# Kernel optimization log

Measured on AMD Instinct MI355X. Metric: run time of the kernel, lower is better.

The kernel has to match this reference:

```python
import math
import jax, jax.numpy as jnp
from jax import lax
import numpy as np

D_MODEL = 1024
BATCH = 2
SEQ = 16384
DEPTH = 2

A_HEADS = 4
A_QK_DIM = 64
A_V_DIM = 2 * A_QK_DIM
B_HEADS = 4
B_DIM = 128
CONV_K = 4
CHUNK = 64
C_HEADS = 8
C_HEAD_DIM = 64
C_Q_LORA = 256
C_KV_LORA = 128
IDX_HEADS = 8
IDX_DIM = 64
INDEX_TOPK = 256
N_BRANCH = 3
D_FF = 4 * D_MODEL
Q_BLOCK = 128
DN_ALPHA = (2 * DEPTH) ** 0.25
DN_BETA = (8 * DEPTH) ** -0.25
NORM_EPS = 1e-6

A_QK_COLS = A_HEADS * 2 * A_QK_DIM
A_V_COLS = A_HEADS * A_V_DIM
B_COLS = B_HEADS * B_DIM
C_OUT = C_HEADS * C_HEAD_DIM
SPLIT_SIZES = (A_QK_COLS, A_QK_COLS, A_V_COLS,
               B_COLS, B_COLS, B_COLS, B_COLS, B_HEADS, B_HEADS,
               C_Q_LORA, C_KV_LORA, IDX_DIM, IDX_HEADS,
               N_BRANCH * D_MODEL)
SPLIT_POINTS = tuple(int(v) for v in np.cumsum(SPLIT_SIZES)[:-1])
IN_COLS = int(sum(SPLIT_SIZES))


def layer_norm(x, g, b):
    xf = x.astype(jnp.float32)
    mu = jnp.mean(xf, -1, keepdims=True)
    var = jnp.mean(jnp.square(xf - mu), -1, keepdims=True)
    return ((xf - mu) * lax.rsqrt(var + NORM_EPS) * g + b).astype(x.dtype)


def rms_norm(x, g):
    xf = x.astype(jnp.float32)
    y = xf * lax.rsqrt(jnp.mean(xf * xf, -1, keepdims=True) + NORM_EPS)
    return (y * g).astype(x.dtype)


def l2_norm(x):
    xf = x.astype(jnp.float32)
    return (xf * lax.rsqrt(jnp.sum(xf * xf, -1, keepdims=True) + NORM_EPS)).astype(x.dtype)


def causal_depthwise_conv(x, w):
    k = w.shape[0]
    return lax.conv_general_dilated(x, w[:, None, :].astype(x.dtype), window_strides=(1,),
                                    padding=[(k - 1, 0)], dimension_numbers=('NWC', 'WIO', 'NWC'),
                                    feature_group_count=x.shape[-1])


def to_blocks(z, nb):
    return z.reshape(z.shape[0], nb, Q_BLOCK, *z.shape[2:]).swapaxes(0, 1)


def diff_attention(q, k, v, lam, subln_g, lam_init):
    bsz, t, h = q.shape[:3]
    nb = t // Q_BLOCK
    scale = A_QK_DIM ** -0.5
    key_pos = jnp.arange(t)

    def block(args):
        qi, start = args
        s = jnp.einsum('bqhcd,bshcd->bhcqs', qi, k).astype(jnp.float32) * scale
        qpos = start + jnp.arange(Q_BLOCK)
        s = jnp.where(key_pos[None, :] <= qpos[:, None], s, -jnp.inf)
        p = jax.nn.softmax(s, axis=-1)
        a = p[:, :, 0] - lam * p[:, :, 1]
        return jnp.einsum('bhqs,bshd->bqhd', a.astype(v.dtype), v)

    o = lax.map(block, (to_blocks(q, nb), jnp.arange(nb) * Q_BLOCK))
    o = o.swapaxes(0, 1).reshape(bsz, t, h, v.shape[-1])
    o = rms_norm(o, subln_g) * (1.0 - lam_init)
    return o.reshape(bsz, t, h * v.shape[-1])


def gated_delta_rule(q, k, v, g, beta):
    bsz, t, h, dk = q.shape
    dv = v.shape[-1]
    n = t // CHUNK
    f32 = jnp.float32

    def chunks(z):
        z = z.astype(f32).reshape(bsz, n, CHUNK, h, *z.shape[3:])
        return jnp.moveaxis(z, 3, 1)

    q, k, v, g, beta = (chunks(z) for z in (q, k, v, g, beta))
    q = q * dk ** -0.5
    g = jnp.cumsum(g, axis=-1)
    idx = jnp.arange(CHUNK)
    lower_incl = idx[:, None] >= idx[None, :]
    strict_lower = idx[:, None] > idx[None, :]
    diff = g[..., :, None] - g[..., None, :]
    decay = jnp.where(lower_incl, jnp.exp(jnp.where(lower_incl, diff, 0.0)), 0.0)
    k_beta = k * beta[..., None]
    low = jnp.where(strict_lower, jnp.einsum('bhncd,bhnsd->bhncs', k_beta, k) * decay, 0.0)
    rhs = jnp.concatenate([v * beta[..., None], k_beta * jnp.exp(g)[..., None]], axis=-1)
    sol = lax.linalg.triangular_solve(low + jnp.eye(CHUNK, dtype=f32), rhs,
                                      left_side=True, lower=True, unit_diagonal=True)
    u, w = sol[..., :dv], sol[..., dv:]
    attn_intra = jnp.einsum('bhncd,bhnsd->bhncs', q, k) * decay
    q_dec = q * jnp.exp(g)[..., None]
    k_dec = k * jnp.exp(g[..., -1:] - g)[..., None]
    g_last = jnp.exp(g[..., -1])

    def step(S, xs):
        q_i, k_i, u_i, w_i, a_i, gl_i = xs
        v_new = u_i - jnp.einsum('bhcd,bhde->bhce', w_i, S)
        o = jnp.einsum('bhcd,bhde->bhce', q_i, S) + jnp.einsum('bhcs,bhse->bhce', a_i, v_new)
        S = S * gl_i[..., None, None] + jnp.einsum('bhcd,bhce->bhde', k_i, v_new)
        return S, o

    xs = tuple(jnp.moveaxis(z, 2, 0) for z in (q_dec, k_dec, u, w, attn_intra, g_last))
    _, o = lax.scan(step, jnp.zeros((bsz, h, dk, dv), f32), xs)
    return jnp.transpose(o, (1, 0, 3, 2, 4)).reshape(bsz, t, h, dv)


def gated_deltanet(q, k, v, z, a, b, conv_w, a_log, dt_bias, norm_g):
    bsz, t, _ = q.shape
    qkv = jax.nn.silu(causal_depthwise_conv(jnp.concatenate([q, k, v], axis=-1), conv_w))
    q, k, v = jnp.split(qkv, 3, axis=-1)
    heads = lambda y: y.reshape(bsz, t, B_HEADS, B_DIM)
    q, k, v = l2_norm(heads(q)), l2_norm(heads(k)), heads(v)
    g = -jnp.exp(a_log.astype(jnp.float32)) * jax.nn.softplus(a.astype(jnp.float32) + dt_bias.astype(jnp.float32))
    beta = jax.nn.sigmoid(b.astype(jnp.float32))
    o = gated_delta_rule(q, k, v, g, beta)
    o = rms_norm(o, norm_g) * jax.nn.silu(heads(z).astype(jnp.float32))
    return o.reshape(bsz, t, B_COLS).astype(z.dtype)


def dsa_attention(q_lat, kv_lat, k_idx, w_idx, q_norm_g, kv_norm_g, kidx_g, kidx_b,
                  w_uq, w_qidx, w_uk, w_uv):
    bsz, t, _ = q_lat.shape
    q_lat = rms_norm(q_lat, q_norm_g)
    c_kv = rms_norm(kv_lat, kv_norm_g)
    q = jnp.einsum('btr,rhd->bthd', q_lat, w_uq)
    q_abs = jnp.einsum('bthd,rhd->bthr', q, w_uk)
    q_idx = jnp.einsum('btr,rhd->bthd', q_lat, w_qidx)
    k_idx = layer_norm(k_idx, kidx_g, kidx_b)
    w_idx = w_idx * (IDX_HEADS ** -0.5 * IDX_DIM ** -0.5)
    n_sel = min(INDEX_TOPK, t // 4)
    nb = t // Q_BLOCK
    key_pos = jnp.arange(t)
    scale = C_HEAD_DIM ** -0.5

    def block(args):
        qa, qi, wi, start = args
        qpos = start + jnp.arange(Q_BLOCK)
        s = jax.nn.relu(jnp.einsum('bqhd,bsd->bqhs', qi, k_idx).astype(jnp.float32))
        score = jnp.einsum('bqhs,bqh->bqs', s, wi.astype(jnp.float32))
        score = jnp.where(key_pos[None, :] <= qpos[:, None], score, -jnp.inf)
        _, sel = lax.top_k(score, n_sel)
        valid = sel <= qpos[None, :, None]
        c_sel = jax.vmap(lambda c, i: c[i])(c_kv, sel)
        logits = jnp.einsum('bqhr,bqkr->bqhk', qa, c_sel).astype(jnp.float32) * scale
        logits = jnp.where(valid[:, :, None, :], logits, -jnp.inf)
        p = jax.nn.softmax(logits, axis=-1).astype(c_sel.dtype)
        return jnp.einsum('bqhk,bqkr->bqhr', p, c_sel)

    o_lat = lax.map(block, (to_blocks(q_abs, nb), to_blocks(q_idx, nb), to_blocks(w_idx, nb),
                            jnp.arange(nb) * Q_BLOCK))
    o_lat = o_lat.swapaxes(0, 1).reshape(bsz, t, C_HEADS, C_KV_LORA)
    o = jnp.einsum('bthr,rhd->bthd', o_lat, w_uv)
    return o.reshape(bsz, t, C_OUT)


def setup_inputs(seed: int = 0) -> dict:
    key = jax.random.key(seed)
    ks = iter(jax.random.split(key, 40))
    nrm = lambda shape, s: jax.random.normal(next(ks), shape, jnp.float32) * s
    gain = lambda shape: 1.0 + nrm(shape, 0.02)
    dt = jnp.exp(jax.random.uniform(next(ks), (DEPTH, B_HEADS), jnp.float32,
                                    math.log(1e-3), math.log(1e-1)))
    return {
        'x': nrm((BATCH, SEQ, D_MODEL), 1.0),
        'w_in': nrm((DEPTH, D_MODEL, IN_COLS), D_MODEL ** -0.5),
        'b_gate': nrm((DEPTH, N_BRANCH * D_MODEL), 0.1),
        'a_lambda': nrm((DEPTH, 4, A_QK_DIM), 0.1),
        'a_subln_g': gain((DEPTH, A_V_DIM)),
        'b_conv_w': nrm((DEPTH, CONV_K, 3 * B_COLS), CONV_K ** -0.5),
        'b_a_log': jnp.log(jax.random.uniform(next(ks), (DEPTH, B_HEADS), jnp.float32, 1.0, 16.0)),
        'b_dt_bias': dt + jnp.log(-jnp.expm1(-dt)),
        'b_norm_g': gain((DEPTH, B_DIM)),
        'c_q_norm_g': gain((DEPTH, C_Q_LORA)),
        'c_kv_norm_g': gain((DEPTH, C_KV_LORA)),
        'c_kidx_g': gain((DEPTH, IDX_DIM)),
        'c_kidx_b': nrm((DEPTH, IDX_DIM), 0.02),
        'c_w_uq': nrm((DEPTH, C_Q_LORA, C_HEADS, C_HEAD_DIM), C_Q_LORA ** -0.5),
        'c_w_qidx': nrm((DEPTH, C_Q_LORA, IDX_HEADS, IDX_DIM), C_Q_LORA ** -0.5),
        'c_w_uk': nrm((DEPTH, C_KV_LORA, C_HEADS, C_HEAD_DIM), C_KV_LORA ** -0.5),
        'c_w_uv': nrm((DEPTH, C_KV_LORA, C_HEADS, C_HEAD_DIM), C_KV_LORA ** -0.5),
        'w_branch_a': nrm((DEPTH, A_V_COLS, D_MODEL), A_V_COLS ** -0.5),
        'w_branch_b': nrm((DEPTH, B_COLS, D_MODEL), B_COLS ** -0.5),
        'w_branch_c': nrm((DEPTH, C_OUT, D_MODEL), C_OUT ** -0.5),
        'w_o': nrm((DEPTH, D_MODEL, D_MODEL), D_MODEL ** -0.5 * DN_BETA),
        'ln1_g': gain((DEPTH, D_MODEL)),
        'ln1_b': nrm((DEPTH, D_MODEL), 0.02),
        'w_ff1': nrm((DEPTH, D_MODEL, D_FF), D_MODEL ** -0.5),
        'w_ff2': nrm((DEPTH, D_FF, D_MODEL), D_FF ** -0.5 * DN_BETA),
        'ln2_g': gain((DEPTH, D_MODEL)),
        'ln2_b': nrm((DEPTH, D_MODEL), 0.02),
    }


def reference(x, w_in, b_gate, a_lambda, a_subln_g, b_conv_w, b_a_log, b_dt_bias, b_norm_g,
              c_q_norm_g, c_kv_norm_g, c_kidx_g, c_kidx_b, c_w_uq, c_w_qidx, c_w_uk, c_w_uv,
              w_branch_a, w_branch_b, w_branch_c, w_o, ln1_g, ln1_b, w_ff1, w_ff2, ln2_g, ln2_b):
    bsz, t, _ = x.shape
    for l in range(DEPTH):
        lam_init = 0.8 - 0.6 * math.exp(-0.3 * l)
        lam_p = a_lambda[l].astype(jnp.float32)
        lam = jnp.exp(jnp.sum(lam_p[0] * lam_p[1])) - jnp.exp(jnp.sum(lam_p[2] * lam_p[3])) + lam_init

        proj = x @ w_in[l]
        (aq, ak, av, bq, bk, bv, bz, ba, bb,
         cq, ckv, cki, cwi, gates) = jnp.split(proj, SPLIT_POINTS, axis=-1)

        y_a = diff_attention(aq.reshape(bsz, t, A_HEADS, 2, A_QK_DIM),
                             ak.reshape(bsz, t, A_HEADS, 2, A_QK_DIM),
                             av.reshape(bsz, t, A_HEADS, A_V_DIM),
                             lam, a_subln_g[l], lam_init)
        y_b = gated_deltanet(bq, bk, bv, bz, ba, bb, b_conv_w[l], b_a_log[l], b_dt_bias[l], b_norm_g[l])
        y_c = dsa_attention(cq, ckv, cki, cwi, c_q_norm_g[l], c_kv_norm_g[l], c_kidx_g[l], c_kidx_b[l],
                            c_w_uq[l], c_w_uqidx[l] if False else c_w_qidx[l], c_w_uk[l], c_w_uv[l])

        g = jax.nn.sigmoid(gates + b_gate[l]).reshape(bsz, t, N_BRANCH, D_MODEL)
        merged = (g[:, :, 0] * (y_a @ w_branch_a[l])
                  + g[:, :, 1] * (y_b @ w_branch_b[l])
                  + g[:, :, 2] * (y_c @ w_branch_c[l]))
        x = layer_norm(DN_ALPHA * x + merged @ w_o[l], ln1_g[l], ln1_b[l])

        hdn = jnp.square(jax.nn.relu(x @ w_ff1[l]))
        x = layer_norm(DN_ALPHA * x + hdn @ w_ff2[l], ln2_g[l], ln2_b[l])
    return x
```

## Files before the change

kernel.hip:

```cpp
#include <hip/hip_runtime.h>
#include <hip/hip_cooperative_groups.h>
#include <cstdio>
namespace cg = cooperative_groups;

#ifndef COOP
#define COOP 1
#endif
#ifndef REP0
#define REP0 1
#define REP1 1
#define REP2 1
#define REP3 1
#define REP4 1
#define REP5 1
#define REP6 1
#endif
#ifndef DUP_GDN
#define DUP_GDN 1
#endif
#ifndef DUP_DIFF
#define DUP_DIFF 1
#endif
#ifndef DUP_DSA1
#define DUP_DSA1 1
#endif
#ifndef DUP_DSA2
#define DUP_DSA2 1
#endif
#ifndef EN_A
#define EN_A 1
#endif
#ifndef EN_B
#define EN_B 1
#endif
#ifndef EN_C
#define EN_C 1
#endif

typedef unsigned short u16;
typedef unsigned int u32;
typedef unsigned long long u64;
using bf16x8 = __attribute__((ext_vector_type(8))) short;
using s16x4 = __attribute__((ext_vector_type(4))) short;
using f32x4 = __attribute__((ext_vector_type(4))) float;
using f32x16 = __attribute__((ext_vector_type(16))) float;
#define DI __device__ __forceinline__

constexpr int NT = 32768, T = 16384, PC = 4048;
constexpr int AQ = 0, AK = 512, AV = 1024, BQ = 1536, BK_ = 2048, BV = 2560, BZ = 3072, BA = 3584, BB = 3588,
              CQ = 3592, CKVc = 3848, CKI = 3976, CWI = 4040, GATES = 4048;
constexpr float EPS = 1e-6f;
constexpr float DN_ALPHA = 1.41421356237f;
constexpr int NTHR = 512;
constexpr int SMEM_BYTES = 153600 + 512;

constexpr size_t al256(size_t x) { return (x + 255) & ~(size_t)255; }
constexpr int LDX = 1088, LDH = 4160, LDQ = 1600;
constexpr int KP1024 = 1088, KP512 = 576, KP256 = 320, KP4096 = 4160;
constexpr size_t SZ_WIN = al256((size_t)7120 * KP1024 * 2), SZ_WQX = al256((size_t)1536 * KP256 * 2), SZ_WBR = al256((size_t)1024 * KP512 * 2),
                 SZ_WBRC = al256((size_t)1024 * KP1024 * 2), SZ_WO = al256((size_t)1024 * KP1024 * 2), SZ_WF1 = al256((size_t)4096 * KP1024 * 2), SZ_WF2 = al256((size_t)1024 * KP4096 * 2);
constexpr size_t O_WIN = 0, O_WQX = O_WIN + SZ_WIN, O_WBRA = O_WQX + SZ_WQX, O_WBRB = O_WBRA + SZ_WBR, O_WBRC = O_WBRB + SZ_WBR,
                 O_WO = O_WBRC + SZ_WBRC, O_WF1 = O_WO + SZ_WO, O_WF2 = O_WF1 + SZ_WF1, LAYER_W = O_WF2 + SZ_WF2;
constexpr size_t O_P = 2 * LAYER_W, O_XB = O_P + (size_t)NT * LDH * 2, O_M = O_XB + (size_t)NT * LDX * 2;
constexpr size_t O_KDT = O_M, O_ATT = O_KDT + 33554432, O_HALO = O_ATT + 16777216, O_KIDX = O_HALO + 4718592, O_CKV = O_KIDX + 4194304,
                 O_MEND = O_CKV + 8388608 + 4194304;
constexpr size_t O_WIDX = O_MEND, O_GL = O_WIDX + (size_t)NT * 8 * 4, O_LAM = O_GL + 8192, O_CNT = O_LAM + 256, WS_NEED = O_CNT + 256;
static_assert(O_MEND - O_M >= (size_t)NT * LDX * 2, "merged alias");

struct Params {
  const float *x, *w_in, *b_gate, *a_lambda, *a_subln_g, *b_conv_w, *b_a_log, *b_dt_bias, *b_norm_g,
      *c_q_norm_g, *c_kv_norm_g, *c_kidx_g, *c_kidx_b, *c_w_uq, *c_w_qidx, *c_w_uk, *c_w_uv,
      *w_branch_a, *w_branch_b, *w_branch_c, *w_o, *ln1_g, *ln1_b, *w_ff1, *w_ff2, *ln2_g, *ln2_b;
  float* out;
  char* ws;
  __device__ __forceinline__ u16* win(int l) const { return (u16*)(ws + l * LAYER_W + O_WIN); }
  __device__ __forceinline__ u16* wqx(int l) const { return (u16*)(ws + l * LAYER_W + O_WQX); }
  __device__ __forceinline__ u16* wbra(int l) const { return (u16*)(ws + l * LAYER_W + O_WBRA); }
  __device__ __forceinline__ u16* wbrb(int l) const { return (u16*)(ws + l * LAYER_W + O_WBRB); }
  __device__ __forceinline__ u16* wbrc(int l) const { return (u16*)(ws + l * LAYER_W + O_WBRC); }
  __device__ __forceinline__ u16* wo(int l) const { return (u16*)(ws + l * LAYER_W + O_WO); }
  __device__ __forceinline__ u16* wf1(int l) const { return (u16*)(ws + l * LAYER_W + O_WF1); }
  __device__ __forceinline__ u16* wf2(int l) const { return (u16*)(ws + l * LAYER_W + O_WF2); }
  __device__ __forceinline__ u16* P() const { return (u16*)(ws + O_P); }
  __device__ __forceinline__ u16* XB() const { return (u16*)(ws + O_XB); }
  __device__ __forceinline__ u16* KDT() const { return (u16*)(ws + O_KDT); }
  __device__ __forceinline__ u16* ATT() const { return (u16*)(ws + O_ATT); }
  __device__ __forceinline__ u16* HALO() const { return (u16*)(ws + O_HALO); }
  __device__ __forceinline__ u16* KIDX() const { return (u16*)(ws + O_KIDX); }
  __device__ __forceinline__ u16* CKV() const { return (u16*)(ws + O_CKV); }
  __device__ __forceinline__ u16* MERGED() const { return (u16*)(ws + O_M); }
  __device__ __forceinline__ float* WIDX() const { return (float*)(ws + O_WIDX); }
  __device__ __forceinline__ float* GL() const { return (float*)(ws + O_GL); }
  __device__ __forceinline__ float* LAM() const { return (float*)(ws + O_LAM); }
  __device__ __forceinline__ u32* CNT() const { return (u32*)(ws + O_CNT); }
};

DI int lbid() { int b = blockIdx.x; asm volatile("" : "+s"(b)); return b; }
DI int lgdim() { int b = gridDim.x; asm volatile("" : "+s"(b)); return b; }
DI int ltid() { int t = threadIdx.x; asm volatile("" : "+v"(t)); return t; }
DI u16 f2bf(float x) { u32 u = __float_as_uint(x); u += 0x7fffu + ((u >> 16) & 1u); return (u16)(u >> 16); }
DI float bf2f(u16 h) { return __uint_as_float(((u32)h) << 16); }
DI u32 pack2(float a, float b) { return (u32)f2bf(a) | ((u32)f2bf(b) << 16); }
DI float bflo(u32 v) { return __uint_as_float(v << 16); }
DI float bfhi(u32 v) { return __uint_as_float(v & 0xffff0000u); }
DI f32x4 mfma16(bf16x8 a, bf16x8 b, f32x4 c) { return __builtin_amdgcn_mfma_f32_16x16x32_bf16(a, b, c, 0, 0, 0); }
DI f32x16 mfma32(bf16x8 a, bf16x8 b, f32x16 c) { return __builtin_amdgcn_mfma_f32_32x32x16_bf16(a, b, c, 0, 0, 0); }
DI int crow(int i, int hh) { return (i & 3) + 8 * (i >> 2) + 4 * hh; }
DI float sigmoidf_(float x) { return 1.f / (1.f + __expf(-x)); }
DI float siluf_(float x) { return x / (1.f + __expf(-x)); }
DI u32 lane_lt_cnt(u64 m) { return __builtin_amdgcn_mbcnt_hi((u32)(m >> 32), __builtin_amdgcn_mbcnt_lo((u32)m, 0)); }

DI bf16x8 pack8(const f32x16& x, int s) {
  u32 p0, p1, p2, p3;
  if (s == 0) {
    asm volatile("v_cvt_pk_bf16_f32 %0, %4, %5\n\tv_cvt_pk_bf16_f32 %1, %6, %7\n\tv_cvt_pk_bf16_f32 %2, %8, %9\n\tv_cvt_pk_bf16_f32 %3, %10, %11\n\ts_nop 1"
                 : "=&v"(p0), "=&v"(p1), "=&v"(p2), "=&v"(p3)
                 : "v"(x[0]), "v"(x[1]), "v"(x[2]), "v"(x[3]), "v"(x[4]), "v"(x[5]), "v"(x[6]), "v"(x[7]));
  } else {
    asm volatile("v_cvt_pk_bf16_f32 %0, %4, %5\n\tv_cvt_pk_bf16_f32 %1, %6, %7\n\tv_cvt_pk_bf16_f32 %2, %8, %9\n\tv_cvt_pk_bf16_f32 %3, %10, %11\n\ts_nop 1"
                 : "=&v"(p0), "=&v"(p1), "=&v"(p2), "=&v"(p3)
                 : "v"(x[8]), "v"(x[9]), "v"(x[10]), "v"(x[11]), "v"(x[12]), "v"(x[13]), "v"(x[14]), "v"(x[15]));
  }
  typedef u32 u32x4 __attribute__((ext_vector_type(4)));
  u32x4 v = {p0, p1, p2, p3};
  return __builtin_bit_cast(bf16x8, v);
}
DI bf16x8 afrag_perm(const char* base, int row, int stride, int kbase, int hh) {
  const char* pr = base + row * stride + (kbase + 4 * hh) * 2;
  s16x4 lo = *(const s16x4*)pr;
  s16x4 hi = *(const s16x4*)(pr + 16);
  return __builtin_shufflevector(lo, hi, 0, 1, 2, 3, 4, 5, 6, 7);
}
DI bf16x8 trfrag(const char* img, int stride, int krow0, int col0, int ln) {
  const int hh = ln >> 5, chalf = (ln >> 4) & 1, q4 = (ln & 15) >> 2, p4 = ln & 3;
  u32 a = (u32)(size_t)(img + (krow0 + 4 * hh + q4) * stride + (col0 + 16 * chalf + 4 * p4) * 2);
  s16x4 lo, hi;
  asm volatile("ds_read_b64_tr_b16 %0, %2\n\tds_read_b64_tr_b16 %1, %3\n\ts_waitcnt lgkmcnt(0)"
               : "=&v"(lo), "=&v"(hi) : "v"(a), "v"(a + 8 * stride) : "memory");
  return __builtin_shufflevector(lo, hi, 0, 1, 2, 3, 4, 5, 6, 7);
}

template <int STRIDE>
DI void trfrag4(const char* img, int krow0, int ln, bf16x8 (&f)[4]) {
  const int hh = ln >> 5, chalf = (ln >> 4) & 1, q4 = (ln & 15) >> 2, p4 = ln & 3;
  const u32 a = (u32)(size_t)(img + (krow0 + 4 * hh + q4) * STRIDE + (16 * chalf + 4 * p4) * 2);
  s16x4 l0, h0, l1, h1, l2, h2, l3, h3;
  asm volatile(
      "ds_read_b64_tr_b16 %0, %8\n\tds_read_b64_tr_b16 %1, %8 offset:%9\n\t"
      "ds_read_b64_tr_b16 %2, %8 offset:64\n\tds_read_b64_tr_b16 %3, %8 offset:%10\n\t"
      "ds_read_b64_tr_b16 %4, %8 offset:128\n\tds_read_b64_tr_b16 %5, %8 offset:%11\n\t"
      "ds_read_b64_tr_b16 %6, %8 offset:192\n\tds_read_b64_tr_b16 %7, %8 offset:%12\n\t"
      "s_waitcnt lgkmcnt(0)"
      : "=&v"(l0), "=&v"(h0), "=&v"(l1), "=&v"(h1), "=&v"(l2), "=&v"(h2), "=&v"(l3), "=&v"(h3)
      : "v"(a), "i"(8 * STRIDE), "i"(8 * STRIDE + 64), "i"(8 * STRIDE + 128), "i"(8 * STRIDE + 192)
      : "memory");
  f[0] = __builtin_shufflevector(l0, h0, 0, 1, 2, 3, 4, 5, 6, 7);
  f[1] = __builtin_shufflevector(l1, h1, 0, 1, 2, 3, 4, 5, 6, 7);
  f[2] = __builtin_shufflevector(l2, h2, 0, 1, 2, 3, 4, 5, 6, 7);
  f[3] = __builtin_shufflevector(l3, h3, 0, 1, 2, 3, 4, 5, 6, 7);
}

template <int MT, int NT>
DI void gemm_core(const u16* __restrict__ A, int lda, const u16* __restrict__ B, int ldb, int K,
                  f32x4 (&acc)[MT][NT], char* smem) {
  constexpr int BM = 64 * MT, BN = 32 * NT;
  constexpr int ASZ = BM * 144, BSZ = BN * 144, BUF = ASZ + BSZ;
  constexpr int NA = BM / 64, NB = BN / 64;
  const int tid = ltid(), l = tid & 63, w = tid >> 6, wm = w >> 1, wn = w & 1;
  const int fr = l & 15, fq = l >> 4;
  uint4 ra0, ra1, ra2, ra3, rb0, rb1, rb2, rb3;
  const int nk = K >> 6;
  const int srow = tid >> 3, sch = tid & 7;
#define GL1(i, kt)                                                                                        \
  if (NA > i) ra##i = *(const uint4*)(A + (size_t)(srow + 64 * i) * lda + (kt) * 64 + sch * 8);           \
  if (NB > i) rb##i = *(const uint4*)(B + (size_t)(srow + 64 * i) * ldb + (kt) * 64 + sch * 8);
#define GLOAD(kt) { GL1(0, kt) GL1(1, kt) GL1(2, kt) GL1(3, kt) }
#define SS1(i)                                                                   \
  if (NA > i) *(uint4*)(as_ + (srow + 64 * i) * 144 + sch * 16) = ra##i;         \
  if (NB > i) *(uint4*)(bs_ + (srow + 64 * i) * 144 + sch * 16) = rb##i;
#define SSTORE(buf)                              \
  {                                              \
    char* as_ = smem + (buf) * BUF;              \
    char* bs_ = as_ + ASZ;                       \
    SS1(0) SS1(1) SS1(2) SS1(3)                  \
  }
  GLOAD(0);
  SSTORE(0);
  __syncthreads();
#pragma unroll 1
  for (int kt = 0; kt < nk; ++kt) {
    if (kt + 1 < nk) GLOAD(kt + 1);
    const char* as = smem + (kt & 1) * BUF;
    const char* bs = as + ASZ;
#pragma unroll
    for (int kk = 0; kk < 2; ++kk) {
      bf16x8 xf[MT], wf[NT];
#pragma unroll
      for (int mi = 0; mi < MT; ++mi)
        xf[mi] = *(const bf16x8*)(as + (wm * (MT * 16) + mi * 16 + fr) * 144 + (kk * 32 + fq * 8) * 2);
#pragma unroll
      for (int ni = 0; ni < NT; ++ni)
        wf[ni] = *(const bf16x8*)(bs + (wn * (NT * 16) + ni * 16 + fr) * 144 + (kk * 32 + fq * 8) * 2);
#pragma unroll
      for (int mi = 0; mi < MT; ++mi)
#pragma unroll
        for (int ni = 0; ni < NT; ++ni) acc[mi][ni] = mfma16(wf[ni], xf[mi], acc[mi][ni]);
    }
    if (kt + 1 < nk) SSTORE((kt + 1) & 1);
    __syncthreads();
  }
#undef GLOAD
#undef SSTORE
#undef GL1
#undef SS1
}
template <int MT, int NT>
DI void zero_acc(f32x4 (&acc)[MT][NT]) {
#pragma unroll
  for (int i = 0; i < MT; ++i)
#pragma unroll
    for (int j = 0; j < NT; ++j) acc[i][j] = f32x4{0.f, 0.f, 0.f, 0.f};
}


DI bool next_tile(int it, int RT, int CT, int PR, int PCc, int& rt, int& ct) {
  const int bid = lbid(), x = bid & 7, j = bid >> 3, J = lgdim() >> 3;
  const int u = j + it * J;
  const int pcols = CT / PCc, npatch = (RT / PR) * pcols;
  const int pid = (u >> 6) * 8 + x;
  if (pid >= npatch) return false;
  const int w = u & 63, pr = pid / pcols, pc = pid - pr * pcols;
  rt = pr * PR + w / PCc;
  ct = pc * PCc + w % PCc;
  return true;
}
DI void transpose_job(const float* __restrict__ src, int K, int N, u16* __restrict__ dst, int ldd, const float* kscale, char* smem) {
  float(*tile)[65] = (float(*)[65])smem;
  const int ntn = (N + 63) >> 6, ntk = K >> 6, tid = ltid();
  for (int t = lbid(); t < ntn * ntk; t += lgdim()) {
    const int tk = t / ntn, tn = t % ntn, k0 = tk * 64, n0 = tn * 64;
    {
      const int n = tid & 63, kb = tid >> 6;
      for (int i = 0; i < 8; ++i) {
        const int k = kb + 8 * i;
        float v = (n0 + n < N) ? src[(size_t)(k0 + k) * N + n0 + n] : 0.f;
        if (kscale) v *= kscale[k0 + k];
        tile[k][n] = v;
      }
    }
    __syncthreads();
    {
      const int k = tid & 63, nb = tid >> 6;
      for (int i = 0; i < 8; ++i) {
        const int n = nb + 8 * i;
        if (n0 + n < N) dst[(size_t)(n0 + n) * ldd + k0 + k] = f2bf(tile[k][n]);
      }
    }
    __syncthreads();
  }
}

DI void phase0(const Params& p, char* smem) {
  const size_t gtid = (size_t)lbid() * NTHR + ltid(), gsz = (size_t)lgdim() * NTHR;
  for (int l = 0; l < 2; ++l) {
    transpose_job(p.w_in + (size_t)l * 1024 * 7120, 1024, 7120, p.win(l), KP1024, nullptr, smem);
    transpose_job(p.w_branch_a + (size_t)l * 512 * 1024, 512, 1024, p.wbra(l), KP512, nullptr, smem);
    transpose_job(p.w_branch_b + (size_t)l * 512 * 1024, 512, 1024, p.wbrb(l), KP512, nullptr, smem);
    transpose_job(p.w_o + (size_t)l * 1024 * 1024, 1024, 1024, p.wo(l), KP1024, nullptr, smem);
    transpose_job(p.w_ff1 + (size_t)l * 1024 * 4096, 1024, 4096, p.wf1(l), KP1024, nullptr, smem);
    transpose_job(p.w_ff2 + (size_t)l * 4096 * 1024, 4096, 1024, p.wf2(l), KP4096, nullptr, smem);
    transpose_job(p.c_w_qidx + (size_t)l * 256 * 512, 256, 512, p.wqx(l) + 1024 * KP256, KP256, p.c_q_norm_g + l * 256, smem);
    {
      const float* uq = p.c_w_uq + (size_t)l * 256 * 512;
      const float* uk = p.c_w_uk + (size_t)l * 128 * 512;
      const float* g = p.c_q_norm_g + l * 256;
      for (size_t e = gtid; e < 1024 * 256; e += gsz) {
        const int n = (int)(e >> 8), k = (int)(e & 255), h = n >> 7, r2 = n & 127;
        const float4* a = (const float4*)(uq + (k * 8 + h) * 64);
        const float4* b = (const float4*)(uk + (r2 * 8 + h) * 64);
        float s = 0.f;
        for (int d = 0; d < 16; ++d) { float4 x = a[d], y = b[d]; s += x.x * y.x + x.y * y.y + x.z * y.z + x.w * y.w; }
        p.wqx(l)[(size_t)n * KP256 + k] = f2bf(s * g[k]);
      }
    }
    {
      const float* uv = p.c_w_uv + (size_t)l * 128 * 512;
      const float* bc = p.w_branch_c + (size_t)l * 512 * 1024;
      for (size_t e = gtid; e < 1024 * 256; e += gsz) {
        const int k = (int)(e >> 8), n4 = (int)(e & 255) * 4, h = k >> 7, r = k & 127;
        const float* a = uv + (r * 8 + h) * 64;
        const float* b = bc + (size_t)(h * 64) * 1024 + n4;
        float4 acc4 = float4{0.f, 0.f, 0.f, 0.f};
#pragma unroll 8
        for (int d = 0; d < 64; ++d) {
          const float4 v = *(const float4*)(b + (size_t)d * 1024);
          const float ad = a[d];
          acc4.x += ad * v.x; acc4.y += ad * v.y; acc4.z += ad * v.z; acc4.w += ad * v.w;
        }
        u16* dst = p.wbrc(l) + (size_t)n4 * KP1024 + k;
        dst[0] = f2bf(acc4.x); dst[KP1024] = f2bf(acc4.y); dst[2 * KP1024] = f2bf(acc4.z); dst[3 * KP1024] = f2bf(acc4.w);
      }
    }
  }
  for (size_t e = gtid; e < (size_t)NT * 1024 / 8; e += gsz) {
    const float4 a = ((const float4*)p.x)[2 * e], b = ((const float4*)p.x)[2 * e + 1];
    uint4 o;
    o.x = pack2(a.x, a.y); o.y = pack2(a.z, a.w); o.z = pack2(b.x, b.y); o.w = pack2(b.z, b.w);
    *(uint4*)(p.XB() + (e >> 7) * LDX + (e & 127) * 8) = o;
  }
  if (gtid < 2) {
    const int l = (int)gtid;
    const float* lp = p.a_lambda + l * 256;
    float s1 = 0.f, s2 = 0.f;
    for (int i = 0; i < 64; ++i) { s1 += lp[i] * lp[64 + i]; s2 += lp[128 + i] * lp[192 + i]; }
    const float lam_init = 0.8f - 0.6f * expf(-0.3f * l);
    p.LAM()[l] = expf(s1) - expf(s2) + lam_init;
    p.LAM()[2 + l] = lam_init;
    for (int i = 0; i < 8; ++i) p.CNT()[l * 8 + i] = 0;
  }
}

DI void ln_phase(const float* S, const float* __restrict__ g, const float* __restrict__ b, u16* XBo, float* fout) {
  const int l = ltid() & 63;
  const int wave = lbid() * 8 + (ltid() >> 6), nw = lgdim() * 8;
  for (int row = wave; row < NT; row += nw) {
    float4 v[4];
    float s = 0.f;
#pragma unroll
    for (int i = 0; i < 4; ++i) { v[i] = *(const float4*)(S + (size_t)row * 1024 + i * 256 + l * 4); s += v[i].x + v[i].y + v[i].z + v[i].w; }
#pragma unroll
    for (int o = 32; o; o >>= 1) s += __shfl_xor(s, o);
    const float mu = s * (1.f / 1024.f);
    float q = 0.f;
#pragma unroll
    for (int i = 0; i < 4; ++i) { float a = v[i].x - mu, bb = v[i].y - mu, c = v[i].z - mu, d = v[i].w - mu; q += a * a + bb * bb + c * c + d * d; }
#pragma unroll
    for (int o = 32; o; o >>= 1) q += __shfl_xor(q, o);
    const float rs = rsqrtf(q * (1.f / 1024.f) + EPS);
#pragma unroll
    for (int i = 0; i < 4; ++i) {
      const int c = i * 256 + l * 4;
      const float4 gg = *(const float4*)(g + c), bb = *(const float4*)(b + c);
      float4 y;
      y.x = (v[i].x - mu) * rs * gg.x + bb.x; y.y = (v[i].y - mu) * rs * gg.y + bb.y;
      y.z = (v[i].z - mu) * rs * gg.z + bb.z; y.w = (v[i].w - mu) * rs * gg.w + bb.w;
      if (fout) *(float4*)(fout + (size_t)row * 1024 + c) = y;
      if (XBo) { uint2 o; o.x = pack2(y.x, y.y); o.y = pack2(y.z, y.w); *(uint2*)(XBo + (size_t)row * LDX + c) = o; }
    }
  }
}

#define EPI_LOOP(MT_, NT_)                                                \
  const int l_ = ltid() & 63, w_ = ltid() >> 6;                           \
  const int wm_ = w_ >> 1, wn_ = w_ & 1, fr_ = l_ & 15, fq_ = l_ >> 4;    \
  _Pragma("unroll") for (int mi = 0; mi < MT_; ++mi)                      \
// ... 877 lines not shown
  }
  const float sc = 0.125f * 1.44269504089f;
#pragma unroll 1
  for (int rep2 = 0; rep2 < DUP_DSA2; ++rep2)
#pragma unroll 1
  for (int qq = 0; qq < 4; ++qq) {
    const int nsel = (qq == 0) ? cnt0 : (qq == 1) ? cnt1 : (qq == 2) ? cnt2 : cnt3;
    const size_t tq = tokbase + t0 + qq;
    bf16x8 qf[8];
    {
      const u16* qab = QX + tq * LDQ + (c31 & 7) * 128 + 8 * hh;
#pragma unroll
      for (int s = 0; s < 8; ++s) qf[s] = *(const bf16x8*)(qab + 16 * s);
    }
    f32x16 O[4];
#pragma unroll
    for (int i = 0; i < 4; ++i)
#pragma unroll
      for (int j = 0; j < 16; ++j) O[i][j] = 0.f;
    float mrun = -INFINITY, lrun = 0.f;
    const int ntile = (nsel + 31) >> 5;
    uint4 gr0, gr1, gr2, gr3, gr4, gr5, gr6, gr7;
#define GGATHER1(i, tt_)                                                                     \
    {                                                                                        \
      const int piece = ln + 64 * i, row = piece >> 4, ch = piece & 15;                      \
      const int idx = ifin[qq * 256 + (tt_) * 32 + row];                                     \
      gr##i = *(const uint4*)(p.CKV() + (tokbase + idx) * 128 + ch * 8);                     \
    }
#define GGATHER(tt_) { GGATHER1(0, tt_) GGATHER1(1, tt_) GGATHER1(2, tt_) GGATHER1(3, tt_) GGATHER1(4, tt_) GGATHER1(5, tt_) GGATHER1(6, tt_) GGATHER1(7, tt_) }
#define GSTORE1(i) { const int piece = ln + 64 * i, row = piece >> 4, ch = piece & 15; *(uint4*)(tile + row * 272 + ch * 16) = gr##i; }
    if (ntile > 0) GGATHER(0)
    for (int tt = 0; tt < ntile; ++tt) {
      GSTORE1(0) GSTORE1(1) GSTORE1(2) GSTORE1(3) GSTORE1(4) GSTORE1(5) GSTORE1(6) GSTORE1(7)
      if (tt + 1 < ntile) GGATHER(tt + 1)
      __builtin_amdgcn_fence(__ATOMIC_RELEASE, "wavefront");
      f32x16 sa;
#pragma unroll
      for (int j = 0; j < 16; ++j) sa[j] = 0.f;
#pragma unroll
      for (int s = 0; s < 8; ++s) sa = mfma32(*(const bf16x8*)(tile + c31 * 272 + (16 * s + 8 * hh) * 2), qf[s], sa);
      float tmax = -INFINITY;
#pragma unroll
      for (int j = 0; j < 16; ++j) {
        if (tt * 32 + crow(j, hh) >= nsel) sa[j] = -INFINITY;
        tmax = fmaxf(tmax, sa[j]);
      }
      tmax = fmaxf(tmax, __shfl_xor(tmax, 32));
      const float mnew = fmaxf(mrun, tmax * sc);
      const float alpha = __builtin_amdgcn_exp2f(mrun - mnew);
      mrun = mnew;
      float psum = 0.f;
#pragma unroll
      for (int j = 0; j < 16; ++j) { const float pv = __builtin_amdgcn_exp2f(sa[j] * sc - mnew); sa[j] = pv; psum += pv; }
      lrun = lrun * alpha + psum;
#pragma unroll
      for (int i = 0; i < 4; ++i)
#pragma unroll
        for (int j = 0; j < 16; ++j) O[i][j] *= alpha;
#pragma unroll
      for (int s2 = 0; s2 < 2; ++s2) {
        const bf16x8 pp = pack8(sa, s2);
        bf16x8 vf[4];
        trfrag4<272>(tile, 16 * s2, ln, vf);
#pragma unroll
        for (int mt = 0; mt < 4; ++mt) O[mt] = mfma32(vf[mt], pp, O[mt]);
      }
      __builtin_amdgcn_fence(__ATOMIC_ACQ_REL, "wavefront");
    }
#undef GGATHER1
#undef GGATHER
#undef GSTORE1
    const float ltot = lrun + __shfl_xor(lrun, 32);
    const float inv = 1.f / ltot;
    if (c31 < 8 && rep2 == DUP_DSA2 - 1) {
      u16* orow = QX + tq * LDQ + c31 * 128;
#pragma unroll
      for (int mt = 0; mt < 4; ++mt)
#pragma unroll
        for (int i4 = 0; i4 < 4; ++i4) {
          uint2 o;
          o.x = pack2(O[mt][4 * i4] * inv, O[mt][4 * i4 + 1] * inv);
          o.y = pack2(O[mt][4 * i4 + 2] * inv, O[mt][4 * i4 + 3] * inv);
          *(uint2*)(orow + 32 * mt + 8 * i4 + 4 * hh) = o;
        }
    }
  }
  __syncthreads();
}

DI void phase_prep(const Params& p, int l, char* smem) {
  if (EN_C) {
    int rt, ct;
    for (int it = 0; next_tile(it, 128, 6, 32, 2, rt, ct); ++it) qx_tile(p, l, rt, ct, smem);
  }
  const int n_gdn = EN_B ? 1024 : 0, n_kp = EN_C ? 512 : 0;
  for (int t = lbid(); t < n_gdn + n_kp; t += lgdim()) {
    if (t < n_gdn) gdn_prep_item(p, l, t, smem);
    else dsa_kprep_item(p, l, t - n_gdn);
  }
}

DI int xcc_id() { return (int)(__builtin_amdgcn_s_getreg((3 << 11) | 20) & 0x7u); }

DI void phase_mixers(const Params& p, int l, char* smem) {
  __shared__ int s_item;
  const int x0 = xcc_id();
  int xs = x0;
  for (;;) {
    __syncthreads();
    {
      int qi = l * 8 + xs;
      asm volatile("" : "+s"(qi));
      if (ltid() == 0) s_item = (int)atomicAdd(p.CNT() + qi, 1u);
    }
    __syncthreads();
    const int it = s_item;
    const int n_gdn = EN_B ? 1 : 0;
    if (it >= n_gdn + 256) {
      xs = (xs + 1) & 7;
      if (xs == x0) break;
      continue;
    }
    const int x = xs;
    if (it < n_gdn) {
#pragma unroll 1
      for (int rep = 0; rep < DUP_GDN; ++rep) gdn_rec_item(p, l, x, smem, rep == DUP_GDN - 1);
    }
    else {
      const int j = it - n_gdn, k = j >> 1;
      if ((j & 1) == 0) { if (EN_A) diff_item(p, l, 127 - k, x, smem); }
      else { if (EN_C) dsa_item(p, l, 511 - (k * 4 + (x >> 1)), x & 1, smem); }
    }
  }
}

DI void run_phase(const Params& p, int ph, char* smem) {
  if (ph == 0) { phase0(p, smem); return; }
  const int l = (ph - 1) / 9, s = (ph - 1) % 9;
  switch (s) {
    case 0: phase_inproj(p, l, smem); break;
    case 1: phase_prep(p, l, smem); break;
    case 2: phase_mixers(p, l, smem); break;
    case 3: phase_merge(p, l, smem); break;
    case 4: phase_resgemm(p, p.MERGED(), LDX, p.wo(l), KP1024, 1024, smem); break;
    case 5: ln_phase(p.out, p.ln1_g + l * 1024, p.ln1_b + l * 1024, p.XB(), nullptr); break;
    case 6: phase_ff1(p, l, smem); break;
    case 7: phase_resgemm(p, p.P(), LDH, p.wf2(l), KP4096, 4096, smem); break;
    case 8: ln_phase(p.out, p.ln2_g + l * 1024, p.ln2_b + l * 1024, (l == 1) ? nullptr : p.XB(), (l == 1) ? p.out : nullptr); break;
  }
}

constexpr int N_PHASES = 19;

#if COOP
DI void gsync() { cg::this_grid().sync(); }
__global__ void __launch_bounds__(512, 1) mega_kernel(Params p, int ph_begin, int ph_end) {
  __shared__ __attribute__((aligned(16))) char smem[SMEM_BYTES];
  for (int r = 0; r < REP0; ++r) { phase0(p, smem); gsync(); }
#pragma unroll 1
  for (int l = 0; l < 2; ++l) {
    for (int r = 0; r < REP1; ++r) { phase_inproj(p, l, smem); gsync(); }
    phase_prep(p, l, smem);
    gsync();
    phase_mixers(p, l, smem);
    gsync();
    for (int r = 0; r < REP2; ++r) { phase_merge(p, l, smem); gsync(); }
    for (int r = 0; r < REP3; ++r) { phase_resgemm(p, p.MERGED(), LDX, p.wo(l), KP1024, 1024, smem); gsync(); }
    for (int r = 0; r < REP4; ++r) { ln_phase(p.out, p.ln1_g + l * 1024, p.ln1_b + l * 1024, p.XB(), nullptr); gsync(); }
    for (int r = 0; r < REP5; ++r) { phase_ff1(p, l, smem); gsync(); }
    for (int r = 0; r < REP6; ++r) { phase_resgemm(p, p.P(), LDH, p.wf2(l), KP4096, 4096, smem); gsync(); }
    ln_phase(p.out, p.ln2_g + l * 1024, p.ln2_b + l * 1024, (l == 1) ? nullptr : p.XB(), (l == 1) ? p.out : nullptr);
    if (l == 0) gsync();
  }
}
#else
__global__ void __launch_bounds__(512, 1) mega_kernel(Params p, int ph_begin, int ph_end) {
  __shared__ __attribute__((aligned(16))) char smem[SMEM_BYTES];
  for (int ph = ph_begin; ph < ph_end; ++ph) run_phase(p, ph, smem);
}
#endif

extern "C" void kernel_launch(void* const* d_in, const int* in_sizes, int n_in, void* d_out, int out_size,
                              void* d_ws, size_t ws_size, hipStream_t stream) {
  static int grid_blocks = 0;
  if (!grid_blocks) {
    int dev = 0, cus = 0, per_cu = 0;
    hipGetDevice(&dev);
    hipDeviceGetAttribute(&cus, hipDeviceAttributeMultiprocessorCount, dev);
    hipOccupancyMaxActiveBlocksPerMultiprocessor(&per_cu, mega_kernel, NTHR, 0);
    if (per_cu < 1) per_cu = 1;
    if (per_cu > 1) per_cu = 1;
    grid_blocks = cus * per_cu;
  }
  Params p{};
  const float** pf = (const float**)&p;
  for (int i = 0; i < 27; ++i) pf[i] = (const float*)d_in[i];
  p.out = (float*)d_out;
  p.ws = (char*)d_ws;
  if (WS_NEED > ws_size) { fprintf(stderr, "workspace too small: need %zu have %zu\n", (size_t)WS_NEED, ws_size); return; }
#if COOP
  int b = 0, e = N_PHASES;
  void* args[] = {&p, &b, &e};
  hipError_t err = hipLaunchCooperativeKernel((void*)mega_kernel, dim3(grid_blocks), dim3(NTHR), args, 0, stream);
  if (err != hipSuccess) fprintf(stderr, "cooperative launch failed: %s (grid %d)\n", hipGetErrorString(err), grid_blocks);
#else
  for (int ph = 0; ph < N_PHASES; ++ph) mega_kernel<<<grid_blocks, NTHR, 0, stream>>>(p, ph, ph + 1);
#endif
}
```

Before: 10.49 ms.

## Add hierarchical per-XCD grid barrier and swizzle GEMM shared-memory tiles

Replaces the cooperative-groups grid sync with a two-level atomic barrier. Blocks first count in per-XCD, then one leader per XCD meets at a global counter, with generation counters and sleep-polling. The goal is to cut the cost of the many grid-wide barriers between phases. Separately, the GEMM shared-memory tiles drop the 144-byte padded row stride for a 128-byte stride with an XOR swizzle, keeping bank conflicts low while saving LDS. The custom barrier depends on correct fences and on a memset before each launch; a memory-ordering mistake could produce races.

```diff
diff --git a/kernel.hip b/kernel.hip
--- a/kernel.hip
+++ b/kernel.hip
@@ -64,7 +64,7 @@
 constexpr size_t O_P = 2 * LAYER_W, O_XB = O_P + (size_t)NT * LDH * 2, O_M = O_XB + (size_t)NT * LDX * 2;
 constexpr size_t O_KDT = O_M, O_ATT = O_KDT + 33554432, O_HALO = O_ATT + 16777216, O_KIDX = O_HALO + 4718592, O_CKV = O_KIDX + 4194304,
                  O_MEND = O_CKV + 8388608 + 4194304;
-constexpr size_t O_WIDX = O_MEND, O_GL = O_WIDX + (size_t)NT * 8 * 4, O_LAM = O_GL + 8192, O_CNT = O_LAM + 256, WS_NEED = O_CNT + 256;
+constexpr size_t O_WIDX = O_MEND, O_GL = O_WIDX + (size_t)NT * 8 * 4, O_LAM = O_GL + 8192, O_CNT = O_LAM + 256, O_BAR = O_CNT + 256, WS_NEED = O_BAR + 4096;
 static_assert(O_MEND - O_M >= (size_t)NT * LDX * 2, "merged alias");
 
 struct Params {
@@ -93,6 +93,7 @@
   __device__ __forceinline__ float* GL() const { return (float*)(ws + O_GL); }
   __device__ __forceinline__ float* LAM() const { return (float*)(ws + O_LAM); }
   __device__ __forceinline__ u32* CNT() const { return (u32*)(ws + O_CNT); }
+  __device__ __forceinline__ u32* BAR() const { return (u32*)(ws + O_BAR); }
 };
 
 DI int lbid() { int b = blockIdx.x; asm volatile("" : "+s"(b)); return b; }
@@ -164,20 +165,22 @@
 DI void gemm_core(const u16* __restrict__ A, int lda, const u16* __restrict__ B, int ldb, int K,
                   f32x4 (&acc)[MT][NT], char* smem) {
   constexpr int BM = 64 * MT, BN = 32 * NT;
-  constexpr int ASZ = BM * 144, BSZ = BN * 144, BUF = ASZ + BSZ;
+  constexpr int ASZ = BM * 128, BSZ = BN * 128, BUF = ASZ + BSZ;
   constexpr int NA = BM / 64, NB = BN / 64;
   const int tid = ltid(), l = tid & 63, w = tid >> 6, wm = w >> 1, wn = w & 1;
   const int fr = l & 15, fq = l >> 4;
   uint4 ra0, ra1, ra2, ra3, rb0, rb1, rb2, rb3;
   const int nk = K >> 6;
   const int srow = tid >> 3, sch = tid & 7;
+  const int ssw = sch ^ ((srow >> 1) & 7);
+  const int fsw = (fr >> 1) & 7;
 #define GL1(i, kt)                                                                                        \
   if (NA > i) ra##i = *(const uint4*)(A + (size_t)(srow + 64 * i) * lda + (kt) * 64 + sch * 8);           \
   if (NB > i) rb##i = *(const uint4*)(B + (size_t)(srow + 64 * i) * ldb + (kt) * 64 + sch * 8);
 #define GLOAD(kt) { GL1(0, kt) GL1(1, kt) GL1(2, kt) GL1(3, kt) }
 #define SS1(i)                                                                   \
-  if (NA > i) *(uint4*)(as_ + (srow + 64 * i) * 144 + sch * 16) = ra##i;         \
-  if (NB > i) *(uint4*)(bs_ + (srow + 64 * i) * 144 + sch * 16) = rb##i;
+  if (NA > i) *(uint4*)(as_ + (srow + 64 * i) * 128 + ssw * 16) = ra##i;         \
+  if (NB > i) *(uint4*)(bs_ + (srow + 64 * i) * 128 + ssw * 16) = rb##i;
 #define SSTORE(buf)                              \
   {                                              \
     char* as_ = smem + (buf) * BUF;              \
@@ -197,10 +200,10 @@
       bf16x8 xf[MT], wf[NT];
 #pragma unroll
       for (int mi = 0; mi < MT; ++mi)
-        xf[mi] = *(const bf16x8*)(as + (wm * (MT * 16) + mi * 16 + fr) * 144 + (kk * 32 + fq * 8) * 2);
+        xf[mi] = *(const bf16x8*)(as + (wm * (MT * 16) + mi * 16 + fr) * 128 + (((kk * 4 + fq) ^ fsw) * 16));
 #pragma unroll
       for (int ni = 0; ni < NT; ++ni)
-        wf[ni] = *(const bf16x8*)(bs + (wn * (NT * 16) + ni * 16 + fr) * 144 + (kk * 32 + fq * 8) * 2);
+        wf[ni] = *(const bf16x8*)(bs + (wn * (NT * 16) + ni * 16 + fr) * 128 + (((kk * 4 + fq) ^ fsw) * 16));
 #pragma unroll
       for (int mi = 0; mi < MT; ++mi)
 #pragma unroll
@@ -1384,11 +1387,51 @@
 
 constexpr int N_PHASES = 19;
 
+
+DI u32 xb_ld(u32* p) { return __hip_atomic_load(p, __ATOMIC_RELAXED, __HIP_MEMORY_SCOPE_AGENT); }
+DI u32 xb_add(u32* p, u32 v) { return __hip_atomic_fetch_add(p, v, __ATOMIC_RELAXED, __HIP_MEMORY_SCOPE_AGENT); }
+DI void fast_sync(u32* bar, int x, const volatile int* st) {
+  asm volatile("s_waitcnt vmcnt(0)" ::: "memory");
+  __syncthreads();
+  if (ltid() == 0) {
+    __builtin_amdgcn_s_waitcnt(0);
+    const u32 nloc = (u32)st[0], nx = (u32)st[1];
+    const u32 old = xb_add(bar + 32 * (8 + x), 1u);
+    const u32 gen = old / nloc;
+    if (old + 1u == (gen + 1u) * nloc) {
+      __builtin_amdgcn_fence(__ATOMIC_RELEASE, "agent");
+      asm volatile("s_waitcnt vmcnt(0)" ::: "memory");
+      const u32 og = xb_add(bar + 32 * 24, 1u);
+      const u32 tg = og / nx;
+      if (og + 1u == (tg + 1u) * nx) xb_add(bar + 32 * 25, 1u);
+      else { while (xb_ld(bar + 32 * 25) == tg) __builtin_amdgcn_s_sleep(1); }
+      __builtin_amdgcn_fence(__ATOMIC_ACQUIRE, "agent");
+      xb_add(bar + 32 * (16 + x), 1u);
+      asm volatile("s_waitcnt vmcnt(0)" ::: "memory");
+    } else {
+      while (xb_ld(bar + 32 * (16 + x)) == gen) __builtin_amdgcn_s_sleep(1);
+      __builtin_amdgcn_fence(__ATOMIC_ACQUIRE, "agent");
+      asm volatile("s_waitcnt vmcnt(0)" ::: "memory");
+    }
+  }
+  __syncthreads();
+}
 #if COOP
 DI void gsync() { cg::this_grid().sync(); }
 __global__ void __launch_bounds__(512, 1) mega_kernel(Params p, int ph_begin, int ph_end) {
   __shared__ __attribute__((aligned(16))) char smem[SMEM_BYTES];
-  for (int r = 0; r < REP0; ++r) { phase0(p, smem); gsync(); }
+  __shared__ int xb_st[2];
+  const int myx = xcc_id();
+  if (ltid() == 0) (void)xb_add(p.BAR() + 32 * myx, 1u);
+  for (int r = 0; r < REP0; ++r) { phase0(p, smem); cg::this_grid().sync(); }
+  if (ltid() == 0) {
+    int mine = 0, cnt = 0;
+    for (int j = 0; j < 8; ++j) { const int c = (int)xb_ld(p.BAR() + 32 * j); cnt += (c > 0) ? 1 : 0; mine = (j == myx) ? c : mine; }
+    xb_st[0] = mine > 0 ? mine : 1;
+    xb_st[1] = cnt > 0 ? cnt : 1;
+  }
+  __syncthreads();
+#define gsync() fast_sync(p.BAR(), myx, xb_st)
 #pragma unroll 1
   for (int l = 0; l < 2; ++l) {
     for (int r = 0; r < REP1; ++r) { phase_inproj(p, l, smem); gsync(); }
@@ -1405,6 +1448,7 @@
     if (l == 0) gsync();
   }
 }
+#undef gsync
 #else
 __global__ void __launch_bounds__(512, 1) mega_kernel(Params p, int ph_begin, int ph_end) {
   __shared__ __attribute__((aligned(16))) char smem[SMEM_BYTES];
@@ -1431,6 +1475,7 @@
   p.ws = (char*)d_ws;
   if (WS_NEED > ws_size) { fprintf(stderr, "workspace too small: need %zu have %zu\n", (size_t)WS_NEED, ws_size); return; }
 #if COOP
+  hipMemsetAsync(p.ws + O_BAR, 0, 4096, stream);
   int b = 0, e = N_PHASES;
   void* args[] = {&p, &b, &e};
   hipError_t err = hipLaunchCooperativeKernel((void*)mega_kernel, dim3(grid_blocks), dim3(NTHR), args, 0, stream);
```

Measured after the change: 10.08 ms. 1.04x faster.
